# Performance work log

Hardware: AMD Instinct MI355X
Metric: run time of the kernel (lower is better)

The kernel has to match this reference:

```python
"""Bidirectional hybrid encoder trunk: DEPTH interleaved pre-norm residual layers.

Layer i uses token mixer (i mod 2):
  0 -> chunked gMLP spatial-gating unit (128-position chunks, per-group 128x128 full position-mixing matrices)
  1 -> grouped-query attention with per-head RMS-normalised q/k and 2-D axial rotary positions, bidirectional,
       swept over 128-query blocks
Every layer is followed by a dense squared-ReLU MLP. One final RMSNorm.

Input  x: (BATCH, SEQ, D_MODEL) float32
Output  : (BATCH, SEQ, D_MODEL)
"""
import jax, jax.numpy as jnp
from jax import lax

D_MODEL = 2048
BATCH = 8
SEQ = 2048
DEPTH = 2

N_MIXERS = 2
N_LAYERS_A = (DEPTH + 1) // 2
N_LAYERS_B = DEPTH // 2

CHUNK = 128
GM_WIDTH = D_MODEL
GM_GROUPS = 16
GM_GROUP_DIM = GM_WIDTH // GM_GROUPS

HEAD_DIM = 128
N_HEADS = D_MODEL // HEAD_DIM
N_KV_HEADS = 4
N_REP = N_HEADS // N_KV_HEADS
Q_BLOCK = 128
GRID_W = 64
AXIS_DIM = HEAD_DIM // 2
ROPE_THETA = 10000.0

D_FF = 4 * D_MODEL

NORM_EPS = 1e-6


def rmsnorm(x, g):
    xf = x.astype(jnp.float32)
    xf = xf * lax.rsqrt(jnp.mean(xf * xf, axis=-1, keepdims=True) + NORM_EPS)
    return (xf * g.astype(jnp.float32)).astype(x.dtype)


def layernorm(x, g, b):
    xf = x.astype(jnp.float32)
    mu = jnp.mean(xf, axis=-1, keepdims=True)
    xc = xf - mu
    var = jnp.mean(xc * xc, axis=-1, keepdims=True)
    y = xc * lax.rsqrt(var + NORM_EPS) * g.astype(jnp.float32) + b.astype(jnp.float32)
    return y.astype(x.dtype)


def gmlp_mixer(h, w_in, ln_g, ln_b, w_s, b_s, w_out):
    """Spatial gating unit: u * (W_s v + b) within 128-position chunks, per channel group."""
    B, S, _ = h.shape
    z = jax.nn.gelu(h @ w_in, approximate=False)
    u, v = z[..., :GM_WIDTH], z[..., GM_WIDTH:]
    v = layernorm(v, ln_g, ln_b)
    v = v.reshape(B, S // CHUNK, CHUNK, GM_GROUPS, GM_GROUP_DIM)
    s = jnp.einsum("gpq,bnqgc->bnpgc", w_s.astype(v.dtype), v)
    s = s + b_s.T.astype(v.dtype)[None, None, :, :, None]
    s = s.reshape(B, S, GM_WIDTH)
    return (u * s) @ w_out


def rope_axis(x, pos):
    """Rotate-half rotary on the last dim of x (size AXIS_DIM) with scalar positions pos (S,)."""
    half = AXIS_DIM // 2
    inv_freq = ROPE_THETA ** (-jnp.arange(0, AXIS_DIM, 2, dtype=jnp.float32) / AXIS_DIM)
    ang = pos[:, None] * inv_freq[None, :]
    cos, sin = jnp.cos(ang), jnp.sin(ang)
    xf = x.astype(jnp.float32)
    x1, x2 = xf[..., :half], xf[..., half:]
    out = jnp.concatenate([x1 * cos - x2 * sin, x2 * cos + x1 * sin], axis=-1)
    return out.astype(x.dtype)


def axial_rope(x, row, col):
    """x: (B, S, heads, HEAD_DIM); first half of dims encode row, second half column."""
    xt = jnp.swapaxes(x, 1, 2)
    xr = rope_axis(xt[..., :AXIS_DIM], row)
    xc = rope_axis(xt[..., AXIS_DIM:], col)
    return jnp.swapaxes(jnp.concatenate([xr, xc], axis=-1), 1, 2)


def attention_mixer(h, w_qkv, q_norm, k_norm, w_o):
    B, S, _ = h.shape
    ROWS = S // GRID_W
    row = jnp.repeat(jnp.arange(ROWS, dtype=jnp.float32), GRID_W)
    col = jnp.tile(jnp.arange(GRID_W, dtype=jnp.float32), ROWS)

    qkv = h @ w_qkv
    q_w = N_HEADS * HEAD_DIM
    kv_w = N_KV_HEADS * HEAD_DIM
    q = qkv[..., :q_w].reshape(B, S, N_HEADS, HEAD_DIM)
    k = qkv[..., q_w:q_w + kv_w].reshape(B, S, N_KV_HEADS, HEAD_DIM)
    v = qkv[..., q_w + kv_w:].reshape(B, S, N_KV_HEADS, HEAD_DIM)

    q = axial_rope(rmsnorm(q, q_norm), row, col)
    k = axial_rope(rmsnorm(k, k_norm), row, col)

    n_blocks = S // Q_BLOCK
    q = q.reshape(B, n_blocks, Q_BLOCK, N_KV_HEADS, N_REP, HEAD_DIM)
    q_blocks = jnp.transpose(q, (1, 0, 3, 4, 2, 5))
    k = jnp.transpose(k, (0, 2, 1, 3))
    v = jnp.transpose(v, (0, 2, 1, 3))
    scale = HEAD_DIM ** -0.5

    def one_block(qb):
        s = jnp.einsum("bgrqd,bgkd->bgrqk", qb, k).astype(jnp.float32) * scale
        p = jax.nn.softmax(s, axis=-1)
        return jnp.einsum("bgrqk,bgkd->bgrqd", p.astype(v.dtype), v)

    o = lax.map(one_block, q_blocks)
    o = jnp.transpose(o, (1, 0, 4, 2, 3, 5)).reshape(B, S, N_HEADS * HEAD_DIM)
    return o @ w_o


def sqrelu_mlp(h, w1, w2):
    a = jax.nn.relu(h @ w1)
    return (a * a) @ w2


def setup_inputs(seed: int = 0) -> dict:
    key = jax.random.key(seed)
    ks = jax.random.split(key, 20)
    f32 = jnp.float32

    def nrm(k, shape, scale):
        return jax.random.normal(k, shape, f32) * scale

    x = jax.random.normal(ks[0], (BATCH, SEQ, D_MODEL), f32)

    gm_w_in = nrm(ks[1], (N_LAYERS_A, D_MODEL, 2 * GM_WIDTH), D_MODEL ** -0.5)
    gm_ln_g = 1.0 + nrm(ks[2], (N_LAYERS_A, GM_WIDTH), 0.02)
    gm_ln_b = nrm(ks[3], (N_LAYERS_A, GM_WIDTH), 0.02)
    gm_w_s = nrm(ks[4], (N_LAYERS_A, GM_GROUPS, CHUNK, CHUNK), CHUNK ** -0.5)
    gm_b_s = 1.0 + nrm(ks[5], (N_LAYERS_A, GM_GROUPS, CHUNK), 0.02)
    gm_w_out = nrm(ks[6], (N_LAYERS_A, GM_WIDTH, D_MODEL), GM_WIDTH ** -0.5)

    qkv_w = (N_HEADS + 2 * N_KV_HEADS) * HEAD_DIM
    attn_w_qkv = nrm(ks[7], (N_LAYERS_B, D_MODEL, qkv_w), D_MODEL ** -0.5)
    attn_q_norm = 1.0 + nrm(ks[8], (N_LAYERS_B, HEAD_DIM), 0.02)
    attn_k_norm = 1.0 + nrm(ks[9], (N_LAYERS_B, HEAD_DIM), 0.02)
    attn_w_o = nrm(ks[10], (N_LAYERS_B, N_HEADS * HEAD_DIM, D_MODEL), (N_HEADS * HEAD_DIM) ** -0.5)

    ffn_w1 = nrm(ks[11], (DEPTH, D_MODEL, D_FF), D_MODEL ** -0.5)
    ffn_w2 = nrm(ks[12], (DEPTH, D_FF, D_MODEL), D_FF ** -0.5)

    norm_mix = 1.0 + nrm(ks[13], (DEPTH, D_MODEL), 0.02)
    norm_ffn = 1.0 + nrm(ks[14], (DEPTH, D_MODEL), 0.02)
    norm_final = 1.0 + nrm(ks[15], (D_MODEL,), 0.02)

    return {
        "x": x,
        "gm_w_in": gm_w_in, "gm_ln_g": gm_ln_g, "gm_ln_b": gm_ln_b,
        "gm_w_s": gm_w_s, "gm_b_s": gm_b_s, "gm_w_out": gm_w_out,
        "attn_w_qkv": attn_w_qkv, "attn_q_norm": attn_q_norm,
        "attn_k_norm": attn_k_norm, "attn_w_o": attn_w_o,
        "ffn_w1": ffn_w1, "ffn_w2": ffn_w2,
        "norm_mix": norm_mix, "norm_ffn": norm_ffn, "norm_final": norm_final,
    }


def reference(x, gm_w_in, gm_ln_g, gm_ln_b, gm_w_s, gm_b_s, gm_w_out,
              attn_w_qkv, attn_q_norm, attn_k_norm, attn_w_o,
              ffn_w1, ffn_w2, norm_mix, norm_ffn, norm_final):
    ia = 0
    ib = 0
    for i in range(DEPTH):
        h = rmsnorm(x, norm_mix[i])
        if i % N_MIXERS == 0:
            x = x + gmlp_mixer(h, gm_w_in[ia], gm_ln_g[ia], gm_ln_b[ia],
                               gm_w_s[ia], gm_b_s[ia], gm_w_out[ia])
            ia += 1
        else:
            x = x + attention_mixer(h, attn_w_qkv[ib], attn_q_norm[ib],
                                    attn_k_norm[ib], attn_w_o[ib])
            ib += 1
        h = rmsnorm(x, norm_ffn[i])
        x = x + sqrelu_mlp(h, ffn_w1[i], ffn_w2[i])
    return rmsnorm(x, norm_final)
```

## Files before the change

kernel.hip:

```cpp
#include <hip/hip_runtime.h>
#include <hip/hip_bf16.h>
#include <hip/hip_cooperative_groups.h>
#include <cstdio>
#include <cstdint>
namespace cg = cooperative_groups;
#define MK_MULTI 0
namespace pg8 {
#define PG8_LAS __attribute__((address_space(3)))
typedef unsigned short bf16_t;
typedef short bf16x8 __attribute__((ext_vector_type(8)));
typedef float f32x4 __attribute__((ext_vector_type(4)));
typedef unsigned u32x4 __attribute__((ext_vector_type(4)));
constexpr int BM = 256, BK = 64, HALF = 128, HTB = HALF * BK * 2  , STAGE_BYTES = 8 * HTB, NXCD = 8, WGM = 8;

__host__ __device__ __forceinline__ int lds_byte(int r, int c) { const int st = (r >> 4) * 2 + (c >> 5), rr = r & 15, cc = c & 31, ob = rr * 64 + cc * 2; return st * 1024 + (ob ^ (((ob >> 9) & 1) << 5)); }
__host__ __device__ __forceinline__ void stage_rc(int b, int& R, int& C) { const int st = b / 1024, sb = b % 1024, swz = sb ^ (((sb >> 9) & 1) << 5); R = (st >> 1) * 16 + swz / 64; C = (st & 1) * 32 + (swz % 64) / 2; }
__host__ __device__ __forceinline__ int perm32(int rho) { const int n = rho >> 4, i = rho & 15; return 8 * (i >> 2) + 4 * n + (i & 3); }

struct Unit { int pm, pn; };
struct Gemm { const bf16_t* A; const bf16_t* Bt; int M, N, K; };

struct StaticOrder {
    int nM, nN, nwg, G, c;
    __host__ __device__ void init(int M, int N, int G_, int c_) { nM = M / BM; nN = N / BM; nwg = nM * nN; G = G_; c = c_; }
    __host__ __device__ bool next(int i, Unit& u) const {
        const long L = (long)i * G + c; if (L >= nwg) return false;
        int wgid = (int)L; { const int q = nwg / NXCD, r = nwg % NXCD, xcd = wgid % NXCD, off = wgid / NXCD; wgid = (xcd < r ? xcd * (q + 1) : r * (q + 1) + (xcd - r) * q) + off; }
        const int nig = WGM * nN, gid = wgid / nig, fm = gid * WGM, gsz = (nM - fm) < WGM ? (nM - fm) : WGM;
        u.pm = fm + ((wgid % nig) % gsz); u.pn = (wgid % nig) / gsz; return true;
    }
    __device__ __forceinline__ void a_ready(const Unit&) const {}
    __device__ __forceinline__ void done(const Unit&) const {}
};

__device__ __forceinline__ unsigned cvt_pk_bf16(float lo, float hi) { unsigned r; asm volatile("v_cvt_pk_bf16_f32 %0, %1, %2" : "=v"(r) : "v"(lo), "v"(hi)); return r; }
typedef float f32x2 __attribute__((ext_vector_type(2)));
__device__ __forceinline__ f32x2 gelu_pk(f32x2 v) {
    const f32x2 av = __builtin_elementwise_abs(v), d = av * 0.2316418882f + 1.0f;
    f32x2 t; t.x = __builtin_amdgcn_rcpf(d.x); t.y = __builtin_amdgcn_rcpf(d.y);
    f32x2 q = t * 0.5307027145f + (-0.7265760135f); q = q * t + 0.7107068705f; q = q * t + (-0.142248368f); q = q * t + 0.127414796f; q = q * t;
    const f32x2 s = (v * v) * (-0.72134752044f);
    f32x2 e; e.x = __builtin_amdgcn_exp2f(s.x); e.y = __builtin_amdgcn_exp2f(s.y);
    const f32x2 m = v * (q * e), r = v - m;
    f32x2 o; o.x = v.x < 0.f ? m.x : r.x; o.y = v.y < 0.f ? m.y : r.y; return o;
}

template <int ACT  > struct EpiBf16 {
    static constexpr bool PERM = true, AFTER_DRAIN = false; static_assert(ACT == 0 || ACT == 1, "EpiBf16: ACT is 0 (none) or 1 (gelu_pk)");
    bf16_t* O; int ldc; const float* bias; int split_cols; size_t split_stride; float scale0;
    __device__ __forceinline__ void operator()(const f32x4 (&acc)[2][2][4][2], const Unit& u, int wr, int wc, int fr, int fq) const {
        const int row0 = u.pm * BM + wr * 64 + fr; int colt = u.pn * BM; bf16_t* base = O;
        float sc = 1.f; if (split_cols) { const int t = colt / split_cols; base += (size_t)t * split_stride; colt -= t * split_cols; if (t == 0) sc = scale0; }
        const int col0 = colt + wc * 32 + 8 * fq, bcol0 = u.pn * BM + wc * 32 + 8 * fq;
        f32x4 bv[2][2];
#pragma unroll
        for (int bj = 0; bj < 2; ++bj)
#pragma unroll
            for (int n = 0; n < 2; ++n) bv[bj][n] = bias ? *(const f32x4*)(bias + bcol0 + bj * HALF + 4 * n) : (f32x4){0.f, 0.f, 0.f, 0.f};
#pragma unroll
        for (int ai = 0; ai < 2; ++ai)
#pragma unroll
            for (int m = 0; m < 4; ++m) { bf16_t* rowp = base + (size_t)(row0 + ai * HALF + m * 16) * ldc + col0;
#pragma unroll
                for (int bj = 0; bj < 2; ++bj) { f32x4 v0 = acc[ai][bj][m][0] + bv[bj][0], v1 = acc[ai][bj][m][1] + bv[bj][1];
                    if (ACT == 1) { f32x2 a = gelu_pk((f32x2){v0[0], v0[1]}), b = gelu_pk((f32x2){v0[2], v0[3]}), c = gelu_pk((f32x2){v1[0], v1[1]}), d = gelu_pk((f32x2){v1[2], v1[3]});
                        v0 = (f32x4){a.x, a.y, b.x, b.y}; v1 = (f32x4){c.x, c.y, d.x, d.y}; }
                    v0 = v0 * sc; v1 = v1 * sc; u32x4 w; w.x = cvt_pk_bf16(v0[0], v0[1]); w.y = cvt_pk_bf16(v0[2], v0[3]); w.z = cvt_pk_bf16(v1[0], v1[1]); w.w = cvt_pk_bf16(v1[2], v1[3]);
                    *(u32x4*)(rowp + bj * HALF) = w; } }
    }
};
struct EpiGeluStats {
    static constexpr bool PERM = true, AFTER_DRAIN = false;
    bf16_t* O; int ldc; f32x2* part; int vt0; int M;
    __device__ __forceinline__ void operator()(const f32x4 (&acc)[2][2][4][2], const Unit& u, int wr, int wc, int fr, int fq) const {
        const int row0 = u.pm * BM + wr * 64 + fr, col0 = u.pn * BM + wc * 32 + 8 * fq;
        const bool isv = u.pn >= vt0;
#pragma unroll
        for (int ai = 0; ai < 2; ++ai)
#pragma unroll
            for (int m = 0; m < 4; ++m) { const int row = row0 + ai * HALF + m * 16; bf16_t* rowp = O + (size_t)row * ldc + col0; float s1 = 0.f, s2 = 0.f;
#pragma unroll
                for (int bj = 0; bj < 2; ++bj) { const f32x4 v0 = acc[ai][bj][m][0], v1 = acc[ai][bj][m][1];
                    const f32x2 a = gelu_pk((f32x2){v0[0], v0[1]}), b = gelu_pk((f32x2){v0[2], v0[3]}), c = gelu_pk((f32x2){v1[0], v1[1]}), d = gelu_pk((f32x2){v1[2], v1[3]});
                    s1 += ((a.x + a.y) + (b.x + b.y)) + ((c.x + c.y) + (d.x + d.y));
                    s2 += ((a.x * a.x + a.y * a.y) + (b.x * b.x + b.y * b.y)) + ((c.x * c.x + c.y * c.y) + (d.x * d.x + d.y * d.y));
                    u32x4 w; w.x = cvt_pk_bf16(a.x, a.y); w.y = cvt_pk_bf16(b.x, b.y); w.z = cvt_pk_bf16(c.x, c.y); w.w = cvt_pk_bf16(d.x, d.y);
                    *(u32x4*)(rowp + bj * HALF) = w; }
                if (isv) { s1 += __shfl_xor(s1, 16); s1 += __shfl_xor(s1, 32); s2 += __shfl_xor(s2, 16); s2 += __shfl_xor(s2, 32);
                    if (fq == 0) part[(size_t)((u.pn - vt0) * 4 + wc) * M + row] = (f32x2){s1, s2}; }
            }
    }
};
struct EpiRelu2 {
    static constexpr bool PERM = true, AFTER_DRAIN = false;
    bf16_t* O; int ldc;
    __device__ __forceinline__ void operator()(const f32x4 (&acc)[2][2][4][2], const Unit& u, int wr, int wc, int fr, int fq) const {
        const int row0 = u.pm * BM + wr * 64 + fr, col0 = u.pn * BM + wc * 32 + 8 * fq;
#pragma unroll
        for (int ai = 0; ai < 2; ++ai)
#pragma unroll
            for (int m = 0; m < 4; ++m) { bf16_t* rowp = O + (size_t)(row0 + ai * HALF + m * 16) * ldc + col0;
#pragma unroll
                for (int bj = 0; bj < 2; ++bj) { f32x4 v0 = acc[ai][bj][m][0], v1 = acc[ai][bj][m][1];
                    v0 = __builtin_elementwise_max(v0, (f32x4){0.f, 0.f, 0.f, 0.f}); v1 = __builtin_elementwise_max(v1, (f32x4){0.f, 0.f, 0.f, 0.f}); v0 = v0 * v0; v1 = v1 * v1;
                    u32x4 w; w.x = cvt_pk_bf16(v0[0], v0[1]); w.y = cvt_pk_bf16(v0[2], v0[3]); w.z = cvt_pk_bf16(v1[0], v1[1]); w.w = cvt_pk_bf16(v1[2], v1[3]);
                    *(u32x4*)(rowp + bj * HALF) = w; } }
    }
};
struct EpiResid {
    static constexpr bool PERM = false, AFTER_DRAIN = false;
    const float* base; float* out; int ldc;
    __device__ __forceinline__ void operator()(const f32x4 (&acc)[2][2][4][2], const Unit& u, int wr, int wc, int fr, int fq) const {
        const int row0 = u.pm * BM + wr * 64 + fr, col0 = u.pn * BM + wc * 32 + 4 * fq;
#pragma unroll
        for (int ai = 0; ai < 2; ++ai)
#pragma unroll
            for (int m = 0; m < 4; ++m) { const size_t off = (size_t)(row0 + ai * HALF + m * 16) * ldc + col0;
#pragma unroll
                for (int bj = 0; bj < 2; ++bj)
#pragma unroll
                    for (int n = 0; n < 2; ++n) { const f32x4 bs = *(const f32x4*)(base + off + bj * HALF + n * 16); *(f32x4*)(out + off + bj * HALF + n * 16) = bs + acc[ai][bj][m][n]; } }
    }
};
template <class Epi, class Sched, bool ALIGN_EPI = false, bool SP2 = false>
__device__ __forceinline__ void gemm_phase(PG8_LAS unsigned char* lds, const Gemm g, const Sched& S, const Epi& E) {
    const int tid = threadIdx.x, wid = __builtin_amdgcn_readfirstlane(tid >> 6), lane = tid & 63, wr = wid >> 2, wc = wid & 3, fr = lane & 15, fq = lane >> 4;
    const int K = g.K, nt = K / BK;
    unsigned voffA[2], voffB[2];
#pragma unroll
    for (int i = 0; i < 2; ++i) { int R, C; stage_rc(tid * 16 + i * 8192, R, C); const int Rb = Epi::PERM ? ((R & ~31) + perm32(R & 31)) : R;
        voffA[i] = (unsigned)(R * K + C) * 2u; voffB[i] = (unsigned)(Rb * K + C) * 2u; }
    const size_t kstep = (size_t)(BK * 2);
    const size_t hstep = (size_t)HALF * K * 2;
    const size_t tstep = 2 * hstep;
    const unsigned ldsw = (unsigned)wid * 1024u;
    const int aoff = lds_byte(wr * 64 + fr, fq * 8), boff = lds_byte(wc * 32 + fr, fq * 8);
#define PG8_SA(b, h) (((b) * 2 + (h)) * HTB)
#define PG8_SB(b, h) ((4 + (b) * 2 + (h)) * HTB)
#define PG8_STAGE(bufoff, gbase, voff) do { _Pragma("unroll") for (int _i = 0; _i < 2; ++_i) \
        __builtin_amdgcn_global_load_lds((const unsigned*)((const char*)(gbase) + (voff)[_i]), (PG8_LAS unsigned*)(lds + (bufoff) + ldsw + _i * 8192), 16, 0, 0); } while (0)
#define PG8_LDA(dst, b, h) do { _Pragma("unroll") for (int m = 0; m < 4; ++m) _Pragma("unroll") for (int k = 0; k < 2; ++k) dst[m][k] = *(const PG8_LAS bf16x8*)(lds + PG8_SA(b, h) + aoff + m * 2048 + k * 1024); } while (0)
#define PG8_LDB(dst, b, h) do { _Pragma("unroll") for (int n = 0; n < 2; ++n) _Pragma("unroll") for (int k = 0; k < 2; ++k) dst[n][k] = *(const PG8_LAS bf16x8*)(lds + PG8_SB(b, h) + boff + n * 2048 + k * 1024); } while (0)
#define PG8_MMA(ai, bj, At, Bt) do { __builtin_amdgcn_s_setprio(1); _Pragma("unroll") for (int m = 0; m < 4; ++m) _Pragma("unroll") for (int n = 0; n < 2; ++n) _Pragma("unroll") for (int k = 0; k < 2; ++k) \
        acc[ai][bj][m][n] = __builtin_amdgcn_mfma_f32_16x16x32_bf16(Bt[n][k], At[m][k], acc[ai][bj][m][n], 0, 0, 0); __builtin_amdgcn_s_setprio(0); } while (0)
#define PG8_WAIT_V(n) asm volatile("s_waitcnt vmcnt(" #n ")" ::: "memory")
#define PG8_WAIT_L(n) asm volatile("s_waitcnt lgkmcnt(" #n ")" ::: "memory")
#define PG8_BAR __builtin_amdgcn_s_barrier()
#define PG8_SCHED __builtin_amdgcn_sched_barrier(0)
    Unit cur, nxt; int ui = 0;
    if (!S.next(0, cur)) return;
    f32x4 acc[2][2][4][2];
#pragma unroll
    for (int a = 0; a < 2; ++a)
#pragma unroll
        for (int b = 0; b < 2; ++b)
#pragma unroll
            for (int m = 0; m < 4; ++m)
#pragma unroll
                for (int n = 0; n < 2; ++n) acc[a][b][m][n] = (f32x4){0.f, 0.f, 0.f, 0.f};
    bf16x8 At[4][2], B0[2][2], B1[2][2];
    const char* cA = (const char*)g.A + (size_t)cur.pm * tstep; const char* cB = (const char*)g.Bt + (size_t)cur.pn * tstep;
    S.a_ready(cur);
    if constexpr (SP2) {
        PG8_STAGE(PG8_SB(0, 0), cB, voffB); PG8_STAGE(PG8_SB(0, 1), cB + hstep, voffB); PG8_STAGE(PG8_SA(0, 0), cA, voffA); PG8_STAGE(PG8_SA(0, 1), cA + hstep, voffA);
        if (wr == 1) PG8_BAR;
        PG8_WAIT_V(2); PG8_BAR;
        PG8_STAGE(PG8_SB(1, 0), cB + kstep, voffB); PG8_STAGE(PG8_SA(1, 0), cA + kstep, voffA); PG8_STAGE(PG8_SB(1, 1), cB + hstep + kstep, voffB);
        PG8_WAIT_V(6); PG8_BAR;
    } else {
        PG8_STAGE(PG8_SB(0, 0), cB, voffB); PG8_STAGE(PG8_SA(0, 0), cA, voffA); PG8_STAGE(PG8_SB(0, 1), cB + hstep, voffB); PG8_STAGE(PG8_SA(0, 1), cA + hstep, voffA);
        if (wr == 1) PG8_BAR;
        PG8_WAIT_V(4); PG8_BAR;
        PG8_STAGE(PG8_SB(1, 0), cB + kstep, voffB); PG8_STAGE(PG8_SA(1, 0), cA + kstep, voffA); PG8_STAGE(PG8_SB(1, 1), cB + hstep + kstep, voffB);
        PG8_WAIT_V(6); PG8_BAR;
// ... 214 lines not shown
  const int tid = threadIdx.x, wid = tid >> 6, lane = tid & 63, r32 = lane & 31, hi = lane >> 5;
  float2* stat = (float2*)(lds + 2 * SHM_V);
  const long tok0 = (long)chunk * 128;
  { const int row = tid >> 2, sub = tid & 3; float s1 = 0.f, s2 = 0.f;
#pragma unroll
    for (int i = 0; i < 8; ++i) { const float2 p = part[(size_t)(sub * 8 + i) * Mrows + tok0 + row]; s1 += p.x; s2 += p.y; }
    s1 += __shfl_xor(s1, 1); s1 += __shfl_xor(s1, 2); s2 += __shfl_xor(s2, 1); s2 += __shfl_xor(s2, 2);
    const float mean = s1 * (1.f / 2048.f), var = fmaxf(s2 * (1.f / 2048.f) - mean * mean, 0.f);
    if (sub == 0) stat[row] = make_float2(mean, rsqrtf(var + 1e-6f)); }
  __syncthreads();
  { const int sr = tid >> 4, sc = (tid & 15) * 8;
    float g8[8], b8[8];
#pragma unroll
    for (int e = 0; e < 8; ++e) { g8[e] = ln_g[g * 128 + sc + e]; b8[e] = ln_b[g * 128 + sc + e]; }
#pragma unroll
    for (int i = 0; i < 4; ++i) { const int q = sr + 32 * i; const bf16x8 raw = *reinterpret_cast<const bf16x8*>(&Z[(tok0 + q) * 4096 + 2048 + g * 128 + sc]); const float2 st = stat[q];
      float f[8];
#pragma unroll
      for (int e = 0; e < 8; ++e) f[e] = (bf2f(raw[e]) - st.x) * st.y * g8[e] + b8[e];
      u32x4 w = {cvtpk(f[0], f[1]), cvtpk(f[2], f[3]), cvtpk(f[4], f[5]), cvtpk(f[6], f[7])};
      *(u32x4*)(lds + (q >> 6) * SHM_V + v_st(q & 63, sc)) = w; } }
  __syncthreads();
  const int pb = wid >> 1, ch = wid & 1, p = 32 * pb + r32;
  bf16x8 pa[2][4];
#pragma unroll
  for (int kt = 0; kt < 2; ++kt)
#pragma unroll
    for (int ks = 0; ks < 4; ++ks) pa[kt][ks] = *reinterpret_cast<const bf16x8*>(&Wsb[(size_t)(g * 128 + p) * 128 + 64 * kt + 16 * ks + 8 * hi]);
  f32x16 o0 = {}, o1 = {};
  const int vb0 = (int)(uintptr_t)lds + v_rd_base(lane);
#pragma unroll
  for (int kt = 0; kt < 2; ++kt) { const int vb = vb0 + kt * (int)SHM_V;
    if (ch == 0) { pv_one<0>(o0, vb, pa[kt][0], pa[kt][1], pa[kt][2], pa[kt][3]); pv_one<1>(o1, vb, pa[kt][0], pa[kt][1], pa[kt][2], pa[kt][3]); }
    else         { pv_one<2>(o0, vb, pa[kt][0], pa[kt][1], pa[kt][2], pa[kt][3]); pv_one<3>(o1, vb, pa[kt][0], pa[kt][1], pa[kt][2], pa[kt][3]); } }
#pragma unroll
  for (int r = 0; r < 16; ++r) { const int prow = 32 * pb + crow(r, hi); const float bias = b_s[g * 128 + prow];
    const long zoff = (tok0 + prow) * 4096 + g * 128 + 64 * ch + r32, goff = (tok0 + prow) * 2048 + g * 128 + 64 * ch + r32;
    const float u0 = __bfloat162float(Z[zoff]), u1 = __bfloat162float(Z[zoff + 32]);
    G[goff] = __float2bfloat16(u0 * (o0[r] + bias)); G[goff + 32] = __float2bfloat16(u1 * (o1[r] + bias)); }
  __syncthreads();
}
}

constexpr int BATCH = 8, SEQ = 2048, DM = 2048, M = BATCH * SEQ, DFF = 8192, GMW = 2048, NQKV = 3072;
constexpr float EPS = 1e-6f;
constexpr size_t MiB = 1u << 20;
constexpr size_t WS_ROPE = 64 * 1024, WS_WSB = 256 * 1024;
constexpr size_t WS_PART = 1 * MiB;
constexpr size_t WS_WIN = 6 * MiB, WS_WOUT = 22 * MiB, WS_WQKV = 30 * MiB, WS_WO = 42 * MiB, WS_W1 = 50 * MiB, WS_W2 = 114 * MiB;
constexpr size_t WS_XN = 178 * MiB;
constexpr size_t WS_BIG = 242 * MiB;
constexpr size_t WS_END = 498 * MiB;
constexpr int LDS_BYTES = 147456;
constexpr int NPHASE = 16;

typedef unsigned short bf16r;
#define LAS __attribute__((address_space(3)))
typedef float f32x4v __attribute__((ext_vector_type(4)));
typedef unsigned v4u __attribute__((ext_vector_type(4)));
__device__ __forceinline__ unsigned f2bf(float f) { unsigned u = __builtin_bit_cast(unsigned, f); return (u + 0x7fffu + ((u >> 16) & 1u)) >> 16; }
__device__ __forceinline__ unsigned pk2(float lo, float hi) { return f2bf(lo) | (f2bf(hi) << 16); }
__device__ __forceinline__ float wave_sum(float v) {
#pragma unroll
    for (int o = 1; o < 64; o <<= 1) v += __shfl_xor(v, o);
    return v;
}
__device__ __forceinline__ void transpose_item(const float* __restrict__ W, int K, int N, bf16r* __restrict__ WT, LAS float* scr, int item, int lane) {
    const int nblk = N / 32, kb = item / nblk, nb = item % nblk, k0 = 64 * kb, n0 = 32 * nb;
#pragma unroll 8
    for (int i = 0; i < 32; ++i) { const int kk = 2 * i + (lane >> 5); scr[kk * 33 + (lane & 31)] = W[(size_t)(k0 + kk) * N + n0 + (lane & 31)]; }
    asm volatile("s_waitcnt lgkmcnt(0)" ::: "memory");
    const int c = lane & 7;
#pragma unroll
    for (int j = 0; j < 4; ++j) { const int n = (lane >> 3) + 8 * j; const LAS float* s = scr + (8 * c) * 33 + n;
        v4u o; o.x = pk2(s[0 * 33], s[1 * 33]); o.y = pk2(s[2 * 33], s[3 * 33]); o.z = pk2(s[4 * 33], s[5 * 33]); o.w = pk2(s[6 * 33], s[7 * 33]);
        *(v4u*)(WT + (size_t)(n0 + n) * K + k0 + 8 * c) = o; }
    asm volatile("s_waitcnt lgkmcnt(0)" ::: "memory");
}
__device__ __forceinline__ void rms_rows_bf16(const float* __restrict__ X, const float* __restrict__ g, bf16r* __restrict__ XN, int gw, int NGW, int lane) {
    for (int m = gw; m < M; m += NGW) {
        const f32x4v* xr = (const f32x4v*)(X + (size_t)m * DM) + lane;
        f32x4v v[8]; float s = 0.f;
#pragma unroll
        for (int j = 0; j < 8; ++j) { v[j] = xr[64 * j]; s += (v[j].x * v[j].x + v[j].y * v[j].y) + (v[j].z * v[j].z + v[j].w * v[j].w); }
        const float rstd = rsqrtf(wave_sum(s) * (1.f / DM) + EPS);
        unsigned long long* o8 = (unsigned long long*)(XN + (size_t)m * DM) + lane;
#pragma unroll
        for (int j = 0; j < 8; ++j) { const f32x4v gv = ((const f32x4v*)g)[lane + 64 * j];
            o8[64 * j] = (unsigned long long)pk2(v[j].x * rstd * gv.x, v[j].y * rstd * gv.y) | ((unsigned long long)pk2(v[j].z * rstd * gv.z, v[j].w * rstd * gv.w) << 32); }
    }
}
__device__ __forceinline__ void rms_rows_f32_inplace(float* __restrict__ X, const float* __restrict__ g, int gw, int NGW, int lane) {
    for (int m = gw; m < M; m += NGW) {
        f32x4v* xr = (f32x4v*)(X + (size_t)m * DM) + lane;
        f32x4v v[8]; float s = 0.f;
#pragma unroll
        for (int j = 0; j < 8; ++j) { v[j] = xr[64 * j]; s += (v[j].x * v[j].x + v[j].y * v[j].y) + (v[j].z * v[j].z + v[j].w * v[j].w); }
        const float rstd = rsqrtf(wave_sum(s) * (1.f / DM) + EPS);
#pragma unroll
        for (int j = 0; j < 8; ++j) { const f32x4v gv = ((const f32x4v*)g)[lane + 64 * j]; xr[64 * j] = v[j] * rstd * gv; }
    }
}
__device__ __forceinline__ void qk_norm_rope(bf16r* __restrict__ QKV, const float* __restrict__ qn, const float* __restrict__ kn, const float2* __restrict__ rope, int gw, int NGW, int lane) {
    const int sub = lane >> 4, j = lane & 15, axis = j >> 3, jj = j & 7, i0 = (jj & 3) * 8;
    for (int it = gw; it < M * 5; it += NGW) {
        const int tok = it / 5, head = (it % 5) * 4 + sub;
        bf16r* p = QKV + (size_t)tok * NQKV + head * 128 + j * 8;
        const v4u raw = *(const v4u*)p;
        float x[8], ot[8]; float ss = 0.f;
#pragma unroll
        for (int e = 0; e < 4; ++e) { x[2 * e] = __uint_as_float(raw[e] << 16); x[2 * e + 1] = __uint_as_float(raw[e] & 0xffff0000u); }
#pragma unroll
        for (int e = 0; e < 8; ++e) ss += x[e] * x[e];
        ss += __shfl_xor(ss, 1); ss += __shfl_xor(ss, 2); ss += __shfl_xor(ss, 4); ss += __shfl_xor(ss, 8);
        const float rstd = rsqrtf(ss * (1.f / 128.f) + EPS);
        const float* gn = (head < 16 ? qn : kn) + j * 8;
#pragma unroll
        for (int e = 0; e < 8; ++e) x[e] = x[e] * rstd * gn[e];
#pragma unroll
        for (int e = 0; e < 8; ++e) ot[e] = __shfl_xor(x[e], 4);
        const int t = tok & (SEQ - 1), pos = axis ? (t & 63) : (t >> 6);
        const float2* cs = rope + pos * 32 + i0;
        float o[8];
#pragma unroll
        for (int e = 0; e < 8; ++e) { const float2 c = cs[e]; o[e] = (jj < 4) ? (x[e] * c.x - ot[e] * c.y) : (x[e] * c.x + ot[e] * c.y); }
        v4u w; w.x = pk2(o[0], o[1]); w.y = pk2(o[2], o[3]); w.z = pk2(o[4], o[5]); w.w = pk2(o[6], o[7]);
        *(v4u*)p = w;
    }
}

struct Args { const float* in[16]; float* out; unsigned char* ws; int ph_lo, ph_hi; };

__global__ void __launch_bounds__(512, 2) mk_fwd(Args a) {
    extern __shared__ __attribute__((aligned(16))) unsigned char lds[];
    cg::grid_group grid = cg::this_grid();
    const int tid = threadIdx.x, lane = tid & 63, wave = __builtin_amdgcn_readfirstlane(tid >> 6);
    const int G = gridDim.x, bx = blockIdx.x;
    const int vcu = (G % 8 == 0) ? (bx % 8) * (G / 8) + bx / 8 : bx;
    const int gw = vcu * 8 + wave, NGW = G * 8;
    unsigned char* ws = a.ws;
    const float* x = a.in[0]; float* out = a.out;
    bf16r* Win_t = (bf16r*)(ws + WS_WIN); bf16r* Wout_t = (bf16r*)(ws + WS_WOUT); bf16r* Wqkv_t = (bf16r*)(ws + WS_WQKV); bf16r* Wo_t = (bf16r*)(ws + WS_WO);
    bf16r* W1_t = (bf16r*)(ws + WS_W1); bf16r* W2_t = (bf16r*)(ws + WS_W2);
    bf16r* XN = (bf16r*)(ws + WS_XN);
    bf16r* Hb = (bf16r*)(ws + WS_BIG); bf16r* Zb = (bf16r*)(ws + WS_BIG); bf16r* Gb = (bf16r*)(ws + WS_BIG + 128 * MiB);
    bf16r* QKV = (bf16r*)(ws + WS_BIG); bf16r* Ob = (bf16r*)(ws + WS_BIG + 96 * MiB);
    float2* part = (float2*)(ws + WS_PART); float2* rope = (float2*)(ws + WS_ROPE); bf16r* Wsb = (bf16r*)(ws + WS_WSB);
    LAS unsigned char* ldsp = (LAS unsigned char*)lds;
    const int lo = a.ph_lo, hi = a.ph_hi;
#ifndef PHMASK
#define PHMASK 0xffff
#endif
#define IN(k) (((PHMASK >> (k)) & 1) && lo <= (k) && (k) < hi)
#define SEAM(k) do { if (IN(k) && IN((k) + 1)) grid.sync(); } while (0)

    if (IN(0)) {
        LAS float* scr = (LAS float*)(ldsp + wave * 16384);
        constexpr int I_IN = (DM / 64) * (2 * GMW / 32), I_OUT = (GMW / 64) * (DM / 32), I_QKV = (DM / 64) * (NQKV / 32), I_O = (DM / 64) * (DM / 32), I_1 = (DM / 64) * (DFF / 32), I_2 = (DFF / 64) * (DM / 32);
        constexpr int NITEMS = I_IN + I_OUT + I_QKV + I_O + 2 * I_1 + 2 * I_2;
        for (int it = gw; it < NITEMS; it += NGW) {
            int r = it;
            if (r < I_IN) { transpose_item(a.in[1], DM, 2 * GMW, Win_t, scr, r, lane); continue; } r -= I_IN;
            if (r < I_OUT) { transpose_item(a.in[6], GMW, DM, Wout_t, scr, r, lane); continue; } r -= I_OUT;
            if (r < I_QKV) { transpose_item(a.in[7], DM, NQKV, Wqkv_t, scr, r, lane); continue; } r -= I_QKV;
            if (r < I_O) { transpose_item(a.in[10], DM, DM, Wo_t, scr, r, lane); continue; } r -= I_O;
            if (r < 2 * I_1) { const int l = r / I_1; transpose_item(a.in[11] + (size_t)l * DM * DFF, DM, DFF, W1_t + (size_t)l * DM * DFF, scr, r % I_1, lane); continue; } r -= 2 * I_1;
            { const int l = r / I_2; transpose_item(a.in[12] + (size_t)l * DM * DFF, DFF, DM, W2_t + (size_t)l * DM * DFF, scr, r % I_2, lane); }
        }
        for (int i = gw * 64 + lane; i < 16 * 128 * 128 / 2; i += NGW * 64) { const float2 w = ((const float2*)a.in[4])[i]; ((unsigned*)Wsb)[i] = pk2(w.x, w.y); }
        for (int i = gw * 64 + lane; i < 64 * 32; i += NGW * 64) { const int pos = i >> 5, fi = i & 31;
            const float inv = powf(10000.f, -(float)(2 * fi) / 64.f); const float ang = (float)pos * inv; rope[i] = make_float2(cosf(ang), sinf(ang)); }
        rms_rows_bf16(x, a.in[13], XN, gw, NGW, lane);
    }
    SEAM(0);
    if (IN(1)) {
        pg8::Gemm g{XN, Win_t, M, 2 * GMW, DM}; pg8::StaticOrder S; S.init(M, 2 * GMW, G, bx);
        pg8::EpiGeluStats E{Zb, 2 * GMW, (pg8::f32x2*)part, GMW / 256, M};
        pg8::gemm_phase<pg8::EpiGeluStats, pg8::StaticOrder, true, true>(ldsp, g, S, E);
    }
    SEAM(1);
    if (IN(2)) {
        for (int u = vcu; u < (M / 128) * 16; u += G)
            att::spatial_unit(u >> 4, u & 15, (const att::bf16*)Zb, part, a.in[2], a.in[3], (const att::bf16*)Wsb, a.in[5], (att::bf16*)Gb, (char*)lds, M);
    }
    SEAM(2);
    if (IN(3)) {
        pg8::Gemm g{Gb, Wout_t, M, DM, GMW}; pg8::StaticOrder S; S.init(M, DM, G, bx);
        pg8::EpiResid E{x, out, DM};
        pg8::gemm_phase<pg8::EpiResid, pg8::StaticOrder, true, true>(ldsp, g, S, E);
    }
    SEAM(3);
#define FFN_PHASES(layer, pb) do { \
        if (IN(pb)) rms_rows_bf16(out, a.in[14] + (size_t)(layer) * DM, XN, gw, NGW, lane); \
        SEAM(pb); \
        if (IN((pb) + 1)) { \
            pg8::Gemm g{XN, W1_t + (size_t)(layer) * DM * DFF, M, DFF, DM}; pg8::StaticOrder S; S.init(M, DFF, G, bx); \
            pg8::EpiRelu2 E{Hb, DFF}; \
            pg8::gemm_phase<pg8::EpiRelu2, pg8::StaticOrder, true, true>(ldsp, g, S, E); \
        } \
        SEAM((pb) + 1); \
        if (IN((pb) + 2)) { \
            pg8::Gemm g{Hb, W2_t + (size_t)(layer) * DM * DFF, M, DM, DFF}; pg8::StaticOrder S; S.init(M, DM, G, bx); \
            pg8::EpiResid E{out, out, DM}; \
            pg8::gemm_phase<pg8::EpiResid, pg8::StaticOrder, true, true>(ldsp, g, S, E); \
        } \
        SEAM((pb) + 2); } while (0)
    FFN_PHASES(0, 4);
    if (IN(7)) rms_rows_bf16(out, a.in[13] + DM, XN, gw, NGW, lane);
    SEAM(7);
    if (IN(8)) {
        pg8::Gemm g{XN, Wqkv_t, M, NQKV, DM}; pg8::StaticOrder S; S.init(M, NQKV, G, bx);
        pg8::EpiBf16<0> E{QKV, NQKV, nullptr, 0, 0, 1.f};
        pg8::gemm_phase<pg8::EpiBf16<0>, pg8::StaticOrder, true, true>(ldsp, g, S, E);
    }
    SEAM(8);
    if (IN(9)) qk_norm_rope(QKV, a.in[8], a.in[9], rope, gw, NGW, lane);
    SEAM(9);
    if (IN(10)) {
#pragma unroll 1
        for (int u = vcu; u < BATCH * 16 * (SEQ / 256); u += G) {
            const int qb = u & 7, rep = (u >> 3) & 3, kvh = (u >> 5) & 3, b = u >> 7, h = kvh * 4 + rep;
            const att::bf16* Qp = (const att::bf16*)QKV + ((size_t)(b * SEQ + qb * 256) * NQKV + h * 128);
            const att::bf16* Kp = (const att::bf16*)QKV + ((size_t)(b * SEQ) * NQKV + 2048 + kvh * 128);
            const att::bf16* Vp = (const att::bf16*)QKV + ((size_t)(b * SEQ) * NQKV + 2560 + kvh * 128);
            att::bf16* Op = (att::bf16*)Ob + ((size_t)(b * SEQ + qb * 256) * DM + h * 128);
            att::attn_dense_body<att::bf16>(Qp, Kp, Vp, Op, SEQ, (char*)lds);
            __syncthreads();
        }
    }
    SEAM(10);
    if (IN(11)) {
        pg8::Gemm g{Ob, Wo_t, M, DM, DM}; pg8::StaticOrder S; S.init(M, DM, G, bx);
        pg8::EpiResid E{out, out, DM};
        pg8::gemm_phase<pg8::EpiResid, pg8::StaticOrder, true, true>(ldsp, g, S, E);
    }
    SEAM(11);
    FFN_PHASES(1, 12);
    if (IN(15)) rms_rows_f32_inplace(out, a.in[15], gw, NGW, lane);
#undef IN
#undef SEAM
}

#ifndef MK_MULTI
#define MK_MULTI 1
#endif
extern "C" void kernel_launch(void* const* d_in, const int* in_sizes, int n_in, void* d_out, int out_size, void* d_ws, size_t ws_size, hipStream_t stream) {
    static int grid = 0;
    if (grid == 0) {
        if (n_in != 16 || in_sizes[0] != M * DM || out_size != M * DM || ws_size < WS_END) { fprintf(stderr, "kernel_launch: unexpected shapes (n_in %d, in0 %d, out %d, ws %zu)\n", n_in, n_in > 0 ? in_sizes[0] : -1, out_size, ws_size); grid = -1; return; }
        if (hipFuncSetAttribute((const void*)mk_fwd, hipFuncAttributeMaxDynamicSharedMemorySize, LDS_BYTES) != hipSuccess) { fprintf(stderr, "kernel_launch: hipFuncSetAttribute failed\n"); grid = -1; return; }
        int dev = 0, cus = 0, per_cu = 0;
        hipGetDevice(&dev); hipDeviceGetAttribute(&cus, hipDeviceAttributeMultiprocessorCount, dev);
        hipOccupancyMaxActiveBlocksPerMultiprocessor(&per_cu, (const void*)mk_fwd, 512, LDS_BYTES);
        if (per_cu < 1) { fprintf(stderr, "kernel_launch: occupancy query says %d blocks per CU\n", per_cu); per_cu = 1; }
        (void)hipGetLastError();
        grid = cus * per_cu;
        fprintf(stderr, "kernel_launch: grid %d (cus %d x %d)\n", grid, cus, per_cu);
    }
    if (grid < 0) return;
    Args a{};
    for (int i = 0; i < 16; ++i) a.in[i] = (const float*)d_in[i];
    a.out = (float*)d_out; a.ws = (unsigned char*)d_ws;
#if MK_MULTI
    for (int p = 0; p < NPHASE; ++p) { a.ph_lo = p; a.ph_hi = p + 1; hipLaunchKernelGGL(mk_fwd, dim3(grid), dim3(512), LDS_BYTES, stream, a); }
#else
    a.ph_lo = 0; a.ph_hi = NPHASE;
    void* args[] = {&a};
    hipError_t e = hipLaunchCooperativeKernel((const void*)mk_fwd, dim3(grid), dim3(512), args, LDS_BYTES, stream);
    if (e != hipSuccess) fprintf(stderr, "kernel_launch: cooperative launch failed: %s (grid %d)\n", hipGetErrorString(e), grid);
#endif
}
```

Before: 3.520 ms.

## Fuse RMSNorm into GEMM epilogues and keep residual stream in bf16

Removes the three standalone RMSNorm phases (16 to 13 grid-synced phases). Residual-add epilogues now write a bf16 residual and per-row partial sums of squares. The next GEMM applies the row rstd in its epilogue, and the norm gains are folded into the transposed W1/Wqkv weights. This saves full passes over the activation and several grid barriers, at the cost of rounding the residual stream to bf16 between layers. Adds debug knobs (DUPMASK, WT_STORES, an rscale argument) and a vmcnt wait before each grid sync.

```diff
diff --git a/kernel.hip b/kernel.hip
--- a/kernel.hip
+++ b/kernel.hip
@@ -69,6 +69,23 @@
                     *(u32x4*)(rowp + bj * HALF) = w; } }
     }
 };
+#ifndef WT_STORES
+#define WT_STORES 0
+#endif
+__device__ __forceinline__ void st16(void* p, u32x4 v) {
+#if WT_STORES
+    asm volatile("global_store_dwordx4 %0, %1, off sc1" :: "v"(p), "v"(v) : "memory");
+#else
+    *(u32x4*)p = v;
+#endif
+}
+__device__ __forceinline__ void st16f(float* p, f32x4 v) {
+#if WT_STORES
+    asm volatile("global_store_dwordx4 %0, %1, off sc1" :: "v"(p), "v"(v) : "memory");
+#else
+    *(f32x4*)p = v;
+#endif
+}
 struct EpiGeluStats {
     static constexpr bool PERM = true, AFTER_DRAIN = false;
     bf16_t* O; int ldc; f32x2* part; int vt0; int M;
@@ -85,7 +102,7 @@
                     s1 += ((a.x + a.y) + (b.x + b.y)) + ((c.x + c.y) + (d.x + d.y));
                     s2 += ((a.x * a.x + a.y * a.y) + (b.x * b.x + b.y * b.y)) + ((c.x * c.x + c.y * c.y) + (d.x * d.x + d.y * d.y));
                     u32x4 w; w.x = cvt_pk_bf16(a.x, a.y); w.y = cvt_pk_bf16(b.x, b.y); w.z = cvt_pk_bf16(c.x, c.y); w.w = cvt_pk_bf16(d.x, d.y);
-                    *(u32x4*)(rowp + bj * HALF) = w; }
+                    st16(rowp + bj * HALF, w); }
                 if (isv) { s1 += __shfl_xor(s1, 16); s1 += __shfl_xor(s1, 32); s2 += __shfl_xor(s2, 16); s2 += __shfl_xor(s2, 32);
                     if (fq == 0) part[(size_t)((u.pn - vt0) * 4 + wc) * M + row] = (f32x2){s1, s2}; }
             }
@@ -104,12 +121,12 @@
                 for (int bj = 0; bj < 2; ++bj) { f32x4 v0 = acc[ai][bj][m][0], v1 = acc[ai][bj][m][1];
                     v0 = __builtin_elementwise_max(v0, (f32x4){0.f, 0.f, 0.f, 0.f}); v1 = __builtin_elementwise_max(v1, (f32x4){0.f, 0.f, 0.f, 0.f}); v0 = v0 * v0; v1 = v1 * v1;
                     u32x4 w; w.x = cvt_pk_bf16(v0[0], v0[1]); w.y = cvt_pk_bf16(v0[2], v0[3]); w.z = cvt_pk_bf16(v1[0], v1[1]); w.w = cvt_pk_bf16(v1[2], v1[3]);
-                    *(u32x4*)(rowp + bj * HALF) = w; } }
+                    st16(rowp + bj * HALF, w); } }
     }
 };
 struct EpiResid {
     static constexpr bool PERM = false, AFTER_DRAIN = false;
-    const float* base; float* out; int ldc;
+    const float* base; float* out; int ldc; float rs;
     __device__ __forceinline__ void operator()(const f32x4 (&acc)[2][2][4][2], const Unit& u, int wr, int wc, int fr, int fq) const {
         const int row0 = u.pm * BM + wr * 64 + fr, col0 = u.pn * BM + wc * 32 + 4 * fq;
 #pragma unroll
@@ -119,7 +136,90 @@
 #pragma unroll
                 for (int bj = 0; bj < 2; ++bj)
 #pragma unroll
-                    for (int n = 0; n < 2; ++n) { const f32x4 bs = *(const f32x4*)(base + off + bj * HALF + n * 16); *(f32x4*)(out + off + bj * HALF + n * 16) = bs + acc[ai][bj][m][n]; } }
+                    for (int n = 0; n < 2; ++n) { const f32x4 bs = *(const f32x4*)(base + off + bj * HALF + n * 16); st16f(out + off + bj * HALF + n * 16, bs + acc[ai][bj][m][n] * rs); } }
+    }
+};
+
+__device__ __forceinline__ float bflo(unsigned w) { return __uint_as_float(w << 16); }
+__device__ __forceinline__ float bfhi(unsigned w) { return __uint_as_float(w & 0xffff0000u); }
+template <bool BASE_F32> struct EpiResidB {
+    static constexpr bool PERM = true, AFTER_DRAIN = false;
+    const float* basef; bf16_t* XB; int ldc; float* part; float rs;
+    __device__ __forceinline__ void operator()(const f32x4 (&acc)[2][2][4][2], const Unit& u, int wr, int wc, int fr, int fq) const {
+        const int row0 = u.pm * BM + wr * 64 + fr, col0 = u.pn * BM + wc * 32 + 8 * fq;
+#pragma unroll
+        for (int ai = 0; ai < 2; ++ai)
+#pragma unroll
+            for (int m = 0; m < 4; ++m) { const int row = row0 + ai * HALF + m * 16; float ss = 0.f;
+#pragma unroll
+                for (int bj = 0; bj < 2; ++bj) { const size_t off = (size_t)row * ldc + col0 + bj * HALF; f32x4 b0, b1;
+                    if (BASE_F32) { b0 = *(const f32x4*)(basef + off); b1 = *(const f32x4*)(basef + off + 4); }
+                    else { const u32x4 r = *(const u32x4*)(XB + off); b0 = (f32x4){bflo(r.x), bfhi(r.x), bflo(r.y), bfhi(r.y)}; b1 = (f32x4){bflo(r.z), bfhi(r.z), bflo(r.w), bfhi(r.w)}; }
+                    const f32x4 v0 = b0 + acc[ai][bj][m][0] * rs, v1 = b1 + acc[ai][bj][m][1] * rs;
+                    u32x4 w; w.x = cvt_pk_bf16(v0[0], v0[1]); w.y = cvt_pk_bf16(v0[2], v0[3]); w.z = cvt_pk_bf16(v1[0], v1[1]); w.w = cvt_pk_bf16(v1[2], v1[3]);
+                    *(u32x4*)(XB + off) = w;
+                    const float q0 = bflo(w.x), q1 = bfhi(w.x), q2 = bflo(w.y), q3 = bfhi(w.y), q4 = bflo(w.z), q5 = bfhi(w.z), q6 = bflo(w.w), q7 = bfhi(w.w);
+                    ss += ((q0 * q0 + q1 * q1) + (q2 * q2 + q3 * q3)) + ((q4 * q4 + q5 * q5) + (q6 * q6 + q7 * q7)); }
+                ss += __shfl_xor(ss, 16); ss += __shfl_xor(ss, 32);
+                if (fq == 0) part[(size_t)row * 32 + u.pn * 4 + wc] = ss; }
+    }
+};
+struct EpiResidF {
+    static constexpr bool PERM = true, AFTER_DRAIN = false;
+    const bf16_t* XB; float* out; int ldc; float rs;
+    __device__ __forceinline__ void operator()(const f32x4 (&acc)[2][2][4][2], const Unit& u, int wr, int wc, int fr, int fq) const {
+        const int row0 = u.pm * BM + wr * 64 + fr, col0 = u.pn * BM + wc * 32 + 8 * fq;
+#pragma unroll
+        for (int ai = 0; ai < 2; ++ai)
+#pragma unroll
+            for (int m = 0; m < 4; ++m) { const int row = row0 + ai * HALF + m * 16;
+#pragma unroll
+                for (int bj = 0; bj < 2; ++bj) { const size_t off = (size_t)row * ldc + col0 + bj * HALF;
+                    const u32x4 r = *(const u32x4*)(XB + off);
+                    const f32x4 b0 = (f32x4){bflo(r.x), bfhi(r.x), bflo(r.y), bfhi(r.y)}, b1 = (f32x4){bflo(r.z), bfhi(r.z), bflo(r.w), bfhi(r.w)};
+                    *(f32x4*)(out + off) = b0 + acc[ai][bj][m][0] * rs; *(f32x4*)(out + off + 4) = b1 + acc[ai][bj][m][1] * rs; } }
+    }
+};
+__device__ __forceinline__ void rstd_table(const float* part, PG8_LAS float* tab, int pm, int ncols, float eps) {
+    const int t = threadIdx.x, r = t >> 1, h = t & 1;
+    const f32x4* p = (const f32x4*)(part + (size_t)(pm * BM + r) * 32 + h * 16);
+    const f32x4 a = p[0], b = p[1], c = p[2], d = p[3];
+    float s = ((a[0] + a[1]) + (a[2] + a[3])) + ((b[0] + b[1]) + (b[2] + b[3])) + ((c[0] + c[1]) + (c[2] + c[3])) + ((d[0] + d[1]) + (d[2] + d[3]));
+    s += __shfl_xor(s, 1);
+    if (h == 0) tab[r] = 1.0f / sqrtf(s / (float)ncols + eps);
+    asm volatile("s_waitcnt lgkmcnt(0)" ::: "memory"); __builtin_amdgcn_s_barrier(); asm volatile("" ::: "memory");
+}
+struct EpiRelu2N {
+    static constexpr bool PERM = true, AFTER_DRAIN = false;
+    bf16_t* O; int ldc; const float* part; PG8_LAS float* tab; int ncols; float eps;
+    __device__ __forceinline__ void operator()(const f32x4 (&acc)[2][2][4][2], const Unit& u, int wr, int wc, int fr, int fq) const {
+        rstd_table(part, tab, u.pm, ncols, eps);
+        const int row0 = u.pm * BM + wr * 64 + fr, col0 = u.pn * BM + wc * 32 + 8 * fq;
+#pragma unroll
+        for (int ai = 0; ai < 2; ++ai)
+#pragma unroll
+            for (int m = 0; m < 4; ++m) { bf16_t* rowp = O + (size_t)(row0 + ai * HALF + m * 16) * ldc + col0; const float rs = tab[ai * HALF + wr * 64 + m * 16 + fr];
+#pragma unroll
+                for (int bj = 0; bj < 2; ++bj) { f32x4 v0 = acc[ai][bj][m][0] * rs, v1 = acc[ai][bj][m][1] * rs;
+                    v0 = __builtin_elementwise_max(v0, (f32x4){0.f, 0.f, 0.f, 0.f}); v1 = __builtin_elementwise_max(v1, (f32x4){0.f, 0.f, 0.f, 0.f}); v0 = v0 * v0; v1 = v1 * v1;
+                    u32x4 w; w.x = cvt_pk_bf16(v0[0], v0[1]); w.y = cvt_pk_bf16(v0[2], v0[3]); w.z = cvt_pk_bf16(v1[0], v1[1]); w.w = cvt_pk_bf16(v1[2], v1[3]);
+                    st16(rowp + bj * HALF, w); } }
+    }
+};
+struct EpiBf16N {
+    static constexpr bool PERM = true, AFTER_DRAIN = false;
+    bf16_t* O; int ldc; const float* part; PG8_LAS float* tab; int ncols; float eps;
+    __device__ __forceinline__ void operator()(const f32x4 (&acc)[2][2][4][2], const Unit& u, int wr, int wc, int fr, int fq) const {
+        rstd_table(part, tab, u.pm, ncols, eps);
+        const int row0 = u.pm * BM + wr * 64 + fr, col0 = u.pn * BM + wc * 32 + 8 * fq;
+#pragma unroll
+        for (int ai = 0; ai < 2; ++ai)
+#pragma unroll
+            for (int m = 0; m < 4; ++m) { bf16_t* rowp = O + (size_t)(row0 + ai * HALF + m * 16) * ldc + col0; const float rs = tab[ai * HALF + wr * 64 + m * 16 + fr];
+#pragma unroll
+                for (int bj = 0; bj < 2; ++bj) { const f32x4 v0 = acc[ai][bj][m][0] * rs, v1 = acc[ai][bj][m][1] * rs;
+                    u32x4 w; w.x = cvt_pk_bf16(v0[0], v0[1]); w.y = cvt_pk_bf16(v0[2], v0[3]); w.z = cvt_pk_bf16(v1[0], v1[1]); w.w = cvt_pk_bf16(v1[2], v1[3]);
+                    st16(rowp + bj * HALF, w); } }
     }
 };
 template <class Epi, class Sched, bool ALIGN_EPI = false, bool SP2 = false>
@@ -440,7 +540,7 @@
 constexpr size_t WS_BIG = 242 * MiB;
 constexpr size_t WS_END = 498 * MiB;
 constexpr int LDS_BYTES = 147456;
-constexpr int NPHASE = 16;
+constexpr int NPHASE = 13;
 
 typedef unsigned short bf16r;
 #define LAS __attribute__((address_space(3)))
@@ -453,10 +553,10 @@
     for (int o = 1; o < 64; o <<= 1) v += __shfl_xor(v, o);
     return v;
 }
-__device__ __forceinline__ void transpose_item(const float* __restrict__ W, int K, int N, bf16r* __restrict__ WT, LAS float* scr, int item, int lane) {
+__device__ __forceinline__ void transpose_item(const float* __restrict__ W, int K, int N, bf16r* __restrict__ WT, LAS float* scr, int item, int lane, const float* __restrict__ gain = nullptr) {
     const int nblk = N / 32, kb = item / nblk, nb = item % nblk, k0 = 64 * kb, n0 = 32 * nb;
 #pragma unroll 8
-    for (int i = 0; i < 32; ++i) { const int kk = 2 * i + (lane >> 5); scr[kk * 33 + (lane & 31)] = W[(size_t)(k0 + kk) * N + n0 + (lane & 31)]; }
+    for (int i = 0; i < 32; ++i) { const int kk = 2 * i + (lane >> 5); float w_ = W[(size_t)(k0 + kk) * N + n0 + (lane & 31)]; if (gain) w_ *= gain[k0 + kk]; scr[kk * 33 + (lane & 31)] = w_; }
     asm volatile("s_waitcnt lgkmcnt(0)" ::: "memory");
     const int c = lane & 7;
 #pragma unroll
@@ -517,7 +617,7 @@
     }
 }
 
-struct Args { const float* in[16]; float* out; unsigned char* ws; int ph_lo, ph_hi; };
+struct Args { const float* in[16]; float* out; unsigned char* ws; int ph_lo, ph_hi; float rscale; int pad; };
 
 __global__ void __launch_bounds__(512, 2) mk_fwd(Args a) {
     extern __shared__ __attribute__((aligned(16))) unsigned char lds[];
@@ -540,7 +640,13 @@
 #define PHMASK 0xffff
 #endif
 #define IN(k) (((PHMASK >> (k)) & 1) && lo <= (k) && (k) < hi)
-#define SEAM(k) do { if (IN(k) && IN((k) + 1)) grid.sync(); } while (0)
+#ifndef DUPMASK
+#define DUPMASK 0
+#endif
+#ifndef XSYNC
+#define XSYNC 0
+#endif
+#define SEAM(k) do { if (IN(k) && IN((k) + 1)) { asm volatile("s_waitcnt vmcnt(0)" ::: "memory"); grid.sync(); } } while (0)
 
     if (IN(0)) {
         LAS float* scr = (LAS float*)(ldsp + wave * 16384);
@@ -550,9 +656,9 @@
             int r = it;
             if (r < I_IN) { transpose_item(a.in[1], DM, 2 * GMW, Win_t, scr, r, lane); continue; } r -= I_IN;
             if (r < I_OUT) { transpose_item(a.in[6], GMW, DM, Wout_t, scr, r, lane); continue; } r -= I_OUT;
-            if (r < I_QKV) { transpose_item(a.in[7], DM, NQKV, Wqkv_t, scr, r, lane); continue; } r -= I_QKV;
+            if (r < I_QKV) { transpose_item(a.in[7], DM, NQKV, Wqkv_t, scr, r, lane, a.in[13] + DM); continue; } r -= I_QKV;
             if (r < I_O) { transpose_item(a.in[10], DM, DM, Wo_t, scr, r, lane); continue; } r -= I_O;
-            if (r < 2 * I_1) { const int l = r / I_1; transpose_item(a.in[11] + (size_t)l * DM * DFF, DM, DFF, W1_t + (size_t)l * DM * DFF, scr, r % I_1, lane); continue; } r -= 2 * I_1;
+            if (r < 2 * I_1) { const int l = r / I_1; transpose_item(a.in[11] + (size_t)l * DM * DFF, DM, DFF, W1_t + (size_t)l * DM * DFF, scr, r % I_1, lane, a.in[14] + (size_t)l * DM); continue; } r -= 2 * I_1;
             { const int l = r / I_2; transpose_item(a.in[12] + (size_t)l * DM * DFF, DFF, DM, W2_t + (size_t)l * DM * DFF, scr, r % I_2, lane); }
         }
         for (int i = gw * 64 + lane; i < 16 * 128 * 128 / 2; i += NGW * 64) { const float2 w = ((const float2*)a.in[4])[i]; ((unsigned*)Wsb)[i] = pk2(w.x, w.y); }
@@ -572,39 +678,38 @@
             att::spatial_unit(u >> 4, u & 15, (const att::bf16*)Zb, part, a.in[2], a.in[3], (const att::bf16*)Wsb, a.in[5], (att::bf16*)Gb, (char*)lds, M);
     }
     SEAM(2);
+    bf16r* XB = XN;
+    float* rpart = (float*)(ws + WS_PART);
+    LAS float* tab = (LAS float*)(ldsp + 131072);
     if (IN(3)) {
         pg8::Gemm g{Gb, Wout_t, M, DM, GMW}; pg8::StaticOrder S; S.init(M, DM, G, bx);
-        pg8::EpiResid E{x, out, DM};
-        pg8::gemm_phase<pg8::EpiResid, pg8::StaticOrder, true, true>(ldsp, g, S, E);
+        pg8::EpiResidB<true> E{x, XB, DM, rpart, a.rscale};
+        pg8::gemm_phase<pg8::EpiResidB<true>, pg8::StaticOrder, true, true>(ldsp, g, S, E);
     }
     SEAM(3);
-#define FFN_PHASES(layer, pb) do { \
-        if (IN(pb)) rms_rows_bf16(out, a.in[14] + (size_t)(layer) * DM, XN, gw, NGW, lane); \
-        SEAM(pb); \
-        if (IN((pb) + 1)) { \
-            pg8::Gemm g{XN, W1_t + (size_t)(layer) * DM * DFF, M, DFF, DM}; pg8::StaticOrder S; S.init(M, DFF, G, bx); \
-            pg8::EpiRelu2 E{Hb, DFF}; \
-            pg8::gemm_phase<pg8::EpiRelu2, pg8::StaticOrder, true, true>(ldsp, g, S, E); \
+#define FFN_UP(layer, ph) do { \
+        if (IN(ph)) { \
+            pg8::Gemm g{XB, W1_t + (size_t)(layer) * DM * DFF, M, DFF, DM}; pg8::StaticOrder S; S.init(M, DFF, G, bx); \
+            pg8::EpiRelu2N E{Hb, DFF, rpart, tab, DM, EPS}; \
+            pg8::gemm_phase<pg8::EpiRelu2N, pg8::StaticOrder, true, true>(ldsp, g, S, E); \
         } \
-        SEAM((pb) + 1); \
-        if (IN((pb) + 2)) { \
-            pg8::Gemm g{Hb, W2_t + (size_t)(layer) * DM * DFF, M, DM, DFF}; pg8::StaticOrder S; S.init(M, DM, G, bx); \
-            pg8::EpiResid E{out, out, DM}; \
-            pg8::gemm_phase<pg8::EpiResid, pg8::StaticOrder, true, true>(ldsp, g, S, E); \
-        } \
-        SEAM((pb) + 2); } while (0)
-    FFN_PHASES(0, 4);
-    if (IN(7)) rms_rows_bf16(out, a.in[13] + DM, XN, gw, NGW, lane);
+        SEAM(ph); } while (0)
+    FFN_UP(0, 4);
+    if (IN(5)) {
+        pg8::Gemm g{Hb, W2_t, M, DM, DFF}; pg8::StaticOrder S; S.init(M, DM, G, bx);
+        pg8::EpiResidB<false> E{nullptr, XB, DM, rpart, a.rscale};
+        pg8::gemm_phase<pg8::EpiResidB<false>, pg8::StaticOrder, true, true>(ldsp, g, S, E);
+    }
+    SEAM(5);
+    if (IN(6)) {
+        pg8::Gemm g{XB, Wqkv_t, M, NQKV, DM}; pg8::StaticOrder S; S.init(M, NQKV, G, bx);
+        pg8::EpiBf16N E{QKV, NQKV, rpart, tab, DM, EPS};
+        pg8::gemm_phase<pg8::EpiBf16N, pg8::StaticOrder, true, true>(ldsp, g, S, E);
+    }
+    SEAM(6);
+    if (IN(7)) qk_norm_rope(QKV, a.in[8], a.in[9], rope, gw, NGW, lane);
     SEAM(7);
     if (IN(8)) {
-        pg8::Gemm g{XN, Wqkv_t, M, NQKV, DM}; pg8::StaticOrder S; S.init(M, NQKV, G, bx);
-        pg8::EpiBf16<0> E{QKV, NQKV, nullptr, 0, 0, 1.f};
-        pg8::gemm_phase<pg8::EpiBf16<0>, pg8::StaticOrder, true, true>(ldsp, g, S, E);
-    }
-    SEAM(8);
-    if (IN(9)) qk_norm_rope(QKV, a.in[8], a.in[9], rope, gw, NGW, lane);
-    SEAM(9);
-    if (IN(10)) {
 #pragma unroll 1
         for (int u = vcu; u < BATCH * 16 * (SEQ / 256); u += G) {
             const int qb = u & 7, rep = (u >> 3) & 3, kvh = (u >> 5) & 3, b = u >> 7, h = kvh * 4 + rep;
@@ -616,15 +721,21 @@
             __syncthreads();
         }
     }
-    SEAM(10);
+    SEAM(8);
+    if (IN(9)) {
+        pg8::Gemm g{Ob, Wo_t, M, DM, DM}; pg8::StaticOrder S; S.init(M, DM, G, bx);
+        pg8::EpiResidB<false> E{nullptr, XB, DM, rpart, a.rscale};
+        pg8::gemm_phase<pg8::EpiResidB<false>, pg8::StaticOrder, true, true>(ldsp, g, S, E);
+    }
+    SEAM(9);
+    FFN_UP(1, 10);
     if (IN(11)) {
-        pg8::Gemm g{Ob, Wo_t, M, DM, DM}; pg8::StaticOrder S; S.init(M, DM, G, bx);
-        pg8::EpiResid E{out, out, DM};
-        pg8::gemm_phase<pg8::EpiResid, pg8::StaticOrder, true, true>(ldsp, g, S, E);
+        pg8::Gemm g{Hb, W2_t + (size_t)DM * DFF, M, DM, DFF}; pg8::StaticOrder S; S.init(M, DM, G, bx);
+        pg8::EpiResidF E{XB, out, DM, a.rscale};
+        pg8::gemm_phase<pg8::EpiResidF, pg8::StaticOrder, true, true>(ldsp, g, S, E);
     }
     SEAM(11);
-    FFN_PHASES(1, 12);
-    if (IN(15)) rms_rows_f32_inplace(out, a.in[15], gw, NGW, lane);
+    if (IN(12)) rms_rows_f32_inplace(out, a.in[15], gw, NGW, lane);
 #undef IN
 #undef SEAM
 }
@@ -650,9 +761,9 @@
     for (int i = 0; i < 16; ++i) a.in[i] = (const float*)d_in[i];
     a.out = (float*)d_out; a.ws = (unsigned char*)d_ws;
 #if MK_MULTI
-    for (int p = 0; p < NPHASE; ++p) { a.ph_lo = p; a.ph_hi = p + 1; hipLaunchKernelGGL(mk_fwd, dim3(grid), dim3(512), LDS_BYTES, stream, a); }
+    for (int p = 0; p < NPHASE; ++p) { a.ph_lo = p; a.ph_hi = p + 1; for (int r = 0; r < ((DUPMASK >> p) & 1) + 1; ++r) { a.rscale = r ? 0.f : 1.f; hipLaunchKernelGGL(mk_fwd, dim3(grid), dim3(512), LDS_BYTES, stream, a); } }
 #else
-    a.ph_lo = 0; a.ph_hi = NPHASE;
+    a.ph_lo = 0; a.ph_hi = NPHASE; a.rscale = 1.f;
     void* args[] = {&a};
     hipError_t e = hipLaunchCooperativeKernel((const void*)mk_fwd, dim3(grid), dim3(512), args, LDS_BYTES, stream);
     if (e != hipSuccess) fprintf(stderr, "kernel_launch: cooperative launch failed: %s (grid %d)\n", hipGetErrorString(e), grid);
```

New measurement: 3.360 ms. 1.05x faster.
